# Kernel tuning notes

Hardware: AMD Instinct MI355X
Metric: run time of the kernel (lower is better)

The kernel has to match this reference:

```python
import math
import jax, jax.numpy as jnp
from jax import lax

D_MODEL = 1024
BATCH = 4
SEQ = 8192
DEPTH = 2

HEAD_DIM = 64
N_META = 16
BLOCK_Q = 128
N_PAD = BLOCK_Q - N_META
NEG = -1e30
SB_HEADS = (D_MODEL // 2) // HEAD_DIM
SB_W = SB_HEADS * HEAD_DIM
DIFF_HEADS = (D_MODEL // 2) // (2 * HEAD_DIM)
DIFF_W = DIFF_HEADS * 2 * HEAD_DIM
EVEN_IN = 3 * SB_W + 3 * DIFF_W
FOX_HEADS = (D_MODEL // 2) // HEAD_DIM
FOX_W = FOX_HEADS * HEAD_DIM
S5_CHANNELS = D_MODEL // 2
S5_GROUP = 16
S5_GROUPS = S5_CHANNELS // S5_GROUP
S5_STATE = 64
ODD_IN = 3 * FOX_W + FOX_HEADS + S5_CHANNELS
D_FF = -(-8 * D_MODEL // (3 * 256)) * 256
N_EVEN = (DEPTH + 1) // 2
N_ODD = DEPTH // 2


def rms_norm(x, g, eps=1e-6):
    xf = x.astype(jnp.float32)
    y = xf * lax.rsqrt(jnp.mean(xf * xf, axis=-1, keepdims=True) + eps)
    return (y * g.astype(jnp.float32)).astype(x.dtype)


def sweep_blocks(block_fn, n_pos):
    starts = jnp.arange(n_pos // BLOCK_Q, dtype=jnp.int32) * BLOCK_Q
    out = lax.map(block_fn, starts)
    nb, b, bq, h, dv = out.shape
    return jnp.transpose(out, (1, 0, 2, 3, 4)).reshape(b, nb * bq, h, dv)


def stick_breaking_attention(q, k, v):
    L = q.shape[1]
    scale = HEAD_DIM ** -0.5
    kpos = jnp.arange(L)

    def block(start):
        qb = lax.dynamic_slice_in_dim(q, start, BLOCK_Q, axis=1)
        qpos = start + jnp.arange(BLOCK_Q)
        logits = jnp.einsum('bqhd,bkhd->bhqk', qb, k).astype(jnp.float32) * scale
        mask = (kpos[None, :] < qpos[:, None]) & (kpos[None, :] >= N_PAD)
        log_beta = jax.nn.log_sigmoid(logits)
        log_1m = jnp.where(mask, jax.nn.log_sigmoid(-logits), 0.0)
        log_w = log_beta + lax.cumsum(log_1m, axis=3, reverse=True) - log_1m
        w = jnp.where(mask, jnp.exp(log_w), 0.0)
        return jnp.einsum('bhqk,bkhd->bqhd', w.astype(v.dtype), v)

    return sweep_blocks(block, L)


def differential_attention(q, k, v, lam):
    L = q.shape[1]
    scale = HEAD_DIM ** -0.5
    kpos = jnp.arange(L)

    def block(start):
        qb = lax.dynamic_slice_in_dim(q, start, BLOCK_Q, axis=1)
        qpos = start + jnp.arange(BLOCK_Q)
        logits = jnp.einsum('bqhcd,bkhcd->bhcqk', qb, k).astype(jnp.float32) * scale
        mask = (kpos[None, :] <= qpos[:, None]) & (kpos[None, :] >= N_PAD)
        p = jax.nn.softmax(jnp.where(mask, logits, NEG), axis=-1)
        w = p[:, :, 0] - lam * p[:, :, 1]
        return jnp.einsum('bhqk,bkhe->bqhe', w.astype(v.dtype), v)

    return sweep_blocks(block, L)


def forgetting_attention(q, k, v, log_f):
    L = q.shape[1]
    scale = HEAD_DIM ** -0.5
    kpos = jnp.arange(L)
    f_cum = jnp.transpose(jnp.cumsum(log_f, axis=1), (0, 2, 1))

    def block(start):
        qb = lax.dynamic_slice_in_dim(q, start, BLOCK_Q, axis=1)
        fq = lax.dynamic_slice_in_dim(f_cum, start, BLOCK_Q, axis=2)
        qpos = start + jnp.arange(BLOCK_Q)
        logits = (jnp.einsum('bqhd,bkhd->bhqk', qb, k).astype(jnp.float32) * scale
                  + fq[..., :, None] - f_cum[..., None, :])
        mask = (kpos[None, :] <= qpos[:, None]) & (kpos[None, :] >= N_PAD)
        p = jax.nn.softmax(jnp.where(mask, logits, NEG), axis=-1)
        return jnp.einsum('bhqk,bkhd->bqhd', p.astype(v.dtype), v)

    return sweep_blocks(block, L)


def s5_glu(u, lam_re, lam_im, log_dt, b_re, b_im, c_re, c_im, d_skip, w_glu, b_glu):
    bsz, L, _ = u.shape
    f32 = jnp.float32
    uf = u.astype(f32).reshape(bsz, L, S5_GROUPS, S5_GROUP)
    lre, lim = lam_re.astype(f32), lam_im.astype(f32)
    dt = jnp.exp(log_dt.astype(f32))[:, None]
    mag = jnp.exp(lre * dt)
    a_re, a_im = mag * jnp.cos(lim * dt), mag * jnp.sin(lim * dt)
    den = lre * lre + lim * lim
    g_re = ((a_re - 1.0) * lre + a_im * lim) / den
    g_im = (a_im * lre - (a_re - 1.0) * lim) / den
    br, bi = b_re.astype(f32), b_im.astype(f32)
    bb_re = g_re[..., None] * br - g_im[..., None] * bi
    bb_im = g_re[..., None] * bi + g_im[..., None] * br
    bu_re = jnp.einsum('blgh,gph->blgp', uf, bb_re)
    bu_im = jnp.einsum('blgh,gph->blgp', uf, bb_im)
    shape_a = (1, L, S5_GROUPS, S5_STATE)
    a_re_l = jnp.broadcast_to(a_re[None, None], shape_a)
    a_im_l = jnp.broadcast_to(a_im[None, None], shape_a)

    def combine(e1, e2):
        a1r, a1i, b1r, b1i = e1
        a2r, a2i, b2r, b2i = e2
        return (a2r * a1r - a2i * a1i, a2r * a1i + a2i * a1r,
                a2r * b1r - a2i * b1i + b2r, a2r * b1i + a2i * b1r + b2i)

    _, _, x_re, x_im = lax.associative_scan(combine, (a_re_l, a_im_l, bu_re, bu_im), axis=1)
    y = (jnp.einsum('blgp,ghp->blgh', x_re, c_re.astype(f32))
         - jnp.einsum('blgp,ghp->blgh', x_im, c_im.astype(f32))
         + d_skip.astype(f32) * uf).reshape(bsz, L, S5_CHANNELS)
    y = jax.nn.gelu(y)
    out = y * jax.nn.sigmoid(y @ w_glu.astype(f32) + b_glu.astype(f32))
    return out.astype(u.dtype)


def even_mixer(h, w_in, w_out, lam_q1, lam_k1, lam_q2, lam_k2, subln_g, lam_init):
    bsz, L, _ = h.shape
    proj = h @ w_in
    sb_q, sb_k, sb_v, df_q, df_k, df_v = jnp.split(
        proj, [SB_W, 2 * SB_W, 3 * SB_W, 3 * SB_W + DIFF_W, 3 * SB_W + 2 * DIFF_W], axis=-1)
    hd = (bsz, L, SB_HEADS, HEAD_DIM)
    sb = stick_breaking_attention(sb_q.reshape(hd), sb_k.reshape(hd), sb_v.reshape(hd))
    f32 = jnp.float32
    lam = (jnp.exp(jnp.sum(lam_q1.astype(f32) * lam_k1.astype(f32)))
           - jnp.exp(jnp.sum(lam_q2.astype(f32) * lam_k2.astype(f32))) + lam_init)
    dqk = (bsz, L, DIFF_HEADS, 2, HEAD_DIM)
    df = differential_attention(df_q.reshape(dqk), df_k.reshape(dqk),
                                df_v.reshape(bsz, L, DIFF_HEADS, 2 * HEAD_DIM), lam)
    df = rms_norm(df, subln_g) * (1.0 - lam_init)
    cat = jnp.concatenate([sb.reshape(bsz, L, SB_W), df.reshape(bsz, L, DIFF_W).astype(h.dtype)], axis=-1)
    return cat @ w_out


def odd_mixer(h, w_in, w_out, b_f, lam_re, lam_im, log_dt, b_re, b_im, c_re, c_im, d_skip, w_glu, b_glu):
    bsz, L, _ = h.shape
    proj = h @ w_in
    q, k, v, f_logit, u = jnp.split(
        proj, [FOX_W, 2 * FOX_W, 3 * FOX_W, 3 * FOX_W + FOX_HEADS], axis=-1)
    hd = (bsz, L, FOX_HEADS, HEAD_DIM)
    log_f = jax.nn.log_sigmoid(f_logit.astype(jnp.float32) + b_f.astype(jnp.float32))
    fox = forgetting_attention(q.reshape(hd), k.reshape(hd), v.reshape(hd), log_f)
    ssm = s5_glu(u, lam_re, lam_im, log_dt, b_re, b_im, c_re, c_im, d_skip, w_glu, b_glu)
    cat = jnp.concatenate([fox.reshape(bsz, L, FOX_W), ssm], axis=-1)
    return cat @ w_out


def swiglu(h, w_gate_up, w_down):
    g, u = jnp.split(h @ w_gate_up, 2, axis=-1)
    return (jax.nn.silu(g) * u) @ w_down


def setup_inputs(seed: int = 0) -> dict:
    key = jax.random.key(seed)
    ks = jax.random.split(key, 32)
    f32 = jnp.float32
    nrm = lambda k, s, sc: jax.random.normal(k, s, f32) * sc
    n_idx = jnp.arange(S5_STATE, dtype=f32)
    return {
        "x": nrm(ks[0], (BATCH, SEQ, D_MODEL), 1.0),
        "meta_tokens": nrm(ks[1], (N_META, D_MODEL), 1.0),
        "norm_mix_g": 1.0 + nrm(ks[2], (DEPTH, D_MODEL), 0.01),
        "norm_ffn_g": 1.0 + nrm(ks[3], (DEPTH, D_MODEL), 0.01),
        "final_norm_g": 1.0 + nrm(ks[4], (D_MODEL,), 0.01),
        "even_w_in": nrm(ks[5], (N_EVEN, D_MODEL, EVEN_IN), D_MODEL ** -0.5),
        "even_w_out": nrm(ks[6], (N_EVEN, SB_W + DIFF_W, D_MODEL), (SB_W + DIFF_W) ** -0.5),
        "diff_lam_q1": nrm(ks[7], (N_EVEN, HEAD_DIM), 0.1),
        "diff_lam_k1": nrm(ks[8], (N_EVEN, HEAD_DIM), 0.1),
        "diff_lam_q2": nrm(ks[9], (N_EVEN, HEAD_DIM), 0.1),
        "diff_lam_k2": nrm(ks[10], (N_EVEN, HEAD_DIM), 0.1),
        "diff_subln_g": 1.0 + nrm(ks[11], (N_EVEN, 2 * HEAD_DIM), 0.01),
        "odd_w_in": nrm(ks[12], (N_ODD, D_MODEL, ODD_IN), D_MODEL ** -0.5),
        "odd_w_out": nrm(ks[13], (N_ODD, FOX_W + S5_CHANNELS, D_MODEL), (FOX_W + S5_CHANNELS) ** -0.5),
        "fox_b_f": jax.random.uniform(ks[14], (N_ODD, FOX_HEADS), f32, 1.0, 4.0),
        "s5_lam_re": -0.5 + nrm(ks[15], (N_ODD, S5_GROUPS, S5_STATE), 0.01),
        "s5_lam_im": math.pi * n_idx + nrm(ks[16], (N_ODD, S5_GROUPS, S5_STATE), 0.01),
        "s5_log_dt": jax.random.uniform(ks[17], (N_ODD, S5_GROUPS), f32, math.log(1e-3), math.log(1e-1)),
        "s5_b_re": nrm(ks[18], (N_ODD, S5_GROUPS, S5_STATE, S5_GROUP), (2 * S5_GROUP) ** -0.5),
        "s5_b_im": nrm(ks[19], (N_ODD, S5_GROUPS, S5_STATE, S5_GROUP), (2 * S5_GROUP) ** -0.5),
        "s5_c_re": nrm(ks[20], (N_ODD, S5_GROUPS, S5_GROUP, S5_STATE), S5_STATE ** -0.5),
        "s5_c_im": nrm(ks[21], (N_ODD, S5_GROUPS, S5_GROUP, S5_STATE), S5_STATE ** -0.5),
        "s5_d": nrm(ks[22], (N_ODD, S5_GROUPS, S5_GROUP), 1.0),
        "s5_w_glu": nrm(ks[23], (N_ODD, S5_CHANNELS, S5_CHANNELS), S5_CHANNELS ** -0.5),
        "s5_b_glu": nrm(ks[24], (N_ODD, S5_CHANNELS), 0.01),
        "ffn_w_gate_up": nrm(ks[25], (DEPTH, D_MODEL, 2 * D_FF), D_MODEL ** -0.5),
        "ffn_w_down": nrm(ks[26], (DEPTH, D_FF, D_MODEL), D_FF ** -0.5),
    }


def reference(x, meta_tokens, norm_mix_g, norm_ffn_g, final_norm_g,
              even_w_in, even_w_out, diff_lam_q1, diff_lam_k1, diff_lam_q2, diff_lam_k2, diff_subln_g,
              odd_w_in, odd_w_out, fox_b_f, s5_lam_re, s5_lam_im, s5_log_dt, s5_b_re, s5_b_im,
              s5_c_re, s5_c_im, s5_d, s5_w_glu, s5_b_glu, ffn_w_gate_up, ffn_w_down):
    bsz = x.shape[0]
    pad = jnp.zeros((bsz, N_PAD, D_MODEL), x.dtype)
    meta = jnp.broadcast_to(meta_tokens[None].astype(x.dtype), (bsz, N_META, D_MODEL))
    h = jnp.concatenate([pad, meta, x], axis=1)
    L = h.shape[1]
    valid = (jnp.arange(L) >= N_PAD).astype(x.dtype)[None, :, None]
    for i in range(DEPTH):
        j = i // 2
        hn = rms_norm(h, norm_mix_g[i])
        if i % 2 == 0:
            lam_init = 0.8 - 0.6 * math.exp(-0.3 * i)
            mix = even_mixer(hn, even_w_in[j], even_w_out[j], diff_lam_q1[j], diff_lam_k1[j],
                             diff_lam_q2[j], diff_lam_k2[j], diff_subln_g[j], lam_init)
        else:
            mix = odd_mixer(hn, odd_w_in[j], odd_w_out[j], fox_b_f[j], s5_lam_re[j], s5_lam_im[j],
                            s5_log_dt[j], s5_b_re[j], s5_b_im[j], s5_c_re[j], s5_c_im[j], s5_d[j],
                            s5_w_glu[j], s5_b_glu[j])
        h = h + mix * valid
        h = h + swiglu(rms_norm(h, norm_ffn_g[i]), ffn_w_gate_up[i], ffn_w_down[i]) * valid
    h = rms_norm(h, final_norm_g)
    return h[:, BLOCK_Q:]
```

## Files before the change

kernel.hip:

```cpp
#include <hip/hip_runtime.h>
#include <hip/hip_cooperative_groups.h>
#include <cstdio>
#include <cstdint>
namespace cg = cooperative_groups;

#define LAS __attribute__((address_space(3)))
constexpr int DM = 1024, NBATCH = 4, SEQ = 8192, LP = 8448, PADR = 240, NMETA = 16, MROWS = NBATCH * LP;
constexpr int DFF = 2816, NW = 8, NTHR = 512;
constexpr float C2 = 0.125f * 1.4426950408889634f;
constexpr float LOG2E = 1.4426950408889634f;
constexpr float RMS_EPS = 1e-6f;
constexpr int LDS_BYTES = 147456;

constexpr size_t MiB = 1u << 20;
constexpr size_t WS_CTL = 0;
constexpr size_t WS_SSQ = 1 * MiB;
constexpr size_t WS_F = 2 * MiB;
constexpr size_t WS_S5A = 4 * MiB;
constexpr size_t WS_S5BB = 4 * MiB + 65536;
constexpr size_t WS_S5CT = 4 * MiB + 65536 + 262144;
constexpr size_t WS_W1F = 4 * MiB + 65536 + 262144 + 131072;
constexpr size_t WS_W0IN = 6 * MiB, WS_W0OUT = 12 * MiB, WS_WGU0 = 14 * MiB, WS_WDN0 = 25 * MiB, WS_W1IN = 31 * MiB, WS_WGLU = 35 * MiB, WS_W1OUT = 36 * MiB, WS_WGU1 = 38 * MiB, WS_WDN1 = 49 * MiB;
constexpr size_t WS_H = 56 * MiB;
constexpr size_t WS_HB = 188 * MiB;
// ... 216 lines not shown
            PG8_LDB(B1, 0, 1); PG8_STAGE(PG8_SB(0, 0), b2, voffB);
            PG8_BAR; PG8_WAIT_L(0); PG8_MMA(0, 1, At, B1); PG8_BAR;
            PG8_LDA(At, 0, 1); PG8_STAGE(PG8_SA(0, 0), a2, voffA);
            PG8_BAR; PG8_WAIT_L(0); PG8_MMA(1, 0, At, B0); PG8_BAR; PG8_SCHED;
            PG8_STAGE(PG8_SB(0, 1), b2 + hstep, voffB);
            PG8_WAIT_V(6); PG8_BAR; PG8_MMA(1, 1, At, B1); PG8_BAR;
            PG8_LDB(B0, 1, 0); PG8_SCHED; PG8_LDA(At, 1, 0); PG8_STAGE(PG8_SA(0, 1), a2 + hstep, voffA);
            PG8_WAIT_L(8); PG8_BAR; PG8_WAIT_L(0); PG8_MMA(0, 0, At, B0); PG8_BAR; PG8_SCHED;
            PG8_LDB(B1, 1, 1); PG8_STAGE(PG8_SB(1, 0), b3, voffB);
            PG8_BAR; PG8_WAIT_L(0); PG8_MMA(0, 1, At, B1); PG8_BAR;
            PG8_LDA(At, 1, 1); PG8_STAGE(PG8_SA(1, 0), a3, voffA);
            PG8_BAR; PG8_WAIT_L(0); PG8_MMA(1, 0, At, B0); PG8_BAR; PG8_SCHED;
            PG8_STAGE(PG8_SB(1, 1), b3 + hstep, voffB);
            PG8_WAIT_V(6); PG8_BAR; PG8_MMA(1, 1, At, B1); PG8_BAR;
            }
        }
        if constexpr (ALIGN_EPI) { if (wr == 0) PG8_BAR; }
        if constexpr (!Epi::AFTER_DRAIN) { E(acc, cur, wr, wc, fr, fq); S.done(cur); }
        if (!has_next) break;
#pragma unroll
        for (int a = 0; a < 2; ++a)
#pragma unroll
            for (int b = 0; b < 2; ++b)
#pragma unroll
                for (int m = 0; m < 4; ++m)
#pragma unroll
                    for (int n = 0; n < 2; ++n) acc[a][b][m][n] = (f32x4){0.f, 0.f, 0.f, 0.f};
        cur = nxt; cA = nA; cB = nB; ++ui;
        if constexpr (ALIGN_EPI) { if (wr == 1) PG8_BAR; }
    }
    PG8_WAIT_V(0);
    if constexpr (!ALIGN_EPI) { if (wr == 0) PG8_BAR; }
    PG8_BAR;
    if constexpr (Epi::AFTER_DRAIN) { E.fused(acc, cur, wr, wc, fr, fq, lds, wid, lane); S.done(cur); }
#undef PG8_SA
#undef PG8_SB
#undef PG8_STAGE
#undef PG8_LDA
#undef PG8_LDB
#undef PG8_MMA
#undef PG8_WAIT_V
#undef PG8_WAIT_L
#undef PG8_BAR
#undef PG8_SCHED
}
}
namespace att {
constexpr int KROW = 144, KBUF = 64 * KROW;
constexpr int VBUF = 16384;
constexpr int L_K = 0, L_V = 2 * KBUF, L_BIAS = L_V + 2 * VBUF, L_FLAG = L_BIAS + 2 * 64 * 4, L_MISC = L_FLAG + 64, L_END = L_MISC + 64;
__device__ __forceinline__ int crow(int r, int hi) { return (r & 3) + 8 * (r >> 2) + 4 * hi; }
__device__ __forceinline__ unsigned cvtpk(float lo, float hi) { unsigned r; asm volatile("v_cvt_pk_bf16_f32 %0, %1, %2" : "=v"(r) : "v"(lo), "v"(hi)); return r; }

struct Args { const bf16_t* qkv; int pitch; int rowb; int u; int qcol, kcol, vcol; const float* F; };

template <int MODE, int NDV, bool BIAS>
__device__ __forceinline__ void run(LAS unsigned char* lds, const Args& a, f32x16 (&o)[NDV], float& l_out) {
    int tid_l = threadIdx.x; asm volatile("" : "+v"(tid_l));
    const int tid = tid_l, lane = tid & 63, w = __builtin_amdgcn_readfirstlane(tid >> 6), r32 = lane & 31, hi = lane >> 5;
    const int qmin = 256 * a.u + 32 * w, qpos = qmin + r32;
    constexpr int NV = NDV / 2;
    bf16x8 qf[4];
    { const bf16_t* qp = a.qkv + (size_t)(a.rowb + qpos) * a.pitch + a.qcol + 8 * hi;
#pragma unroll
      for (int d0 = 0; d0 < 4; ++d0) qf[d0] = *(const bf16x8*)(qp + 16 * d0); }
    const int kr = tid >> 3, kc = tid & 7;
    const bf16_t* kg = a.qkv + (size_t)(a.rowb + kr) * a.pitch + a.kcol + 8 * kc;
    const unsigned klds = kr * KROW + kc * 16;
    const bf16_t* vg[NV]; unsigned vlds[NV];
#pragma unroll
    for (int j = 0; j < NV; ++j) {
        int vr, ch; if (NDV == 2) { vr = tid >> 3; ch = tid & 7; } else { vr = (tid >> 4) + 32 * j; ch = tid & 15; }
        vg[j] = a.qkv + (size_t)(a.rowb + vr) * a.pitch + a.vcol + 8 * ch;
        vlds[j] = (vr >> 3) * (NDV * 512) + (ch >> 2) * 512 + (vr & 7) * 64 + (ch & 3) * 16;
    }
    const size_t tstride = (size_t)64 * a.pitch;
    float fq0 = 0.f; if (BIAS) fq0 = a.F[256 * a.u];
    const int ntile = 4 * a.u + 1;
#define ATT_TILE(i) (MODE == 0 ? (4 * a.u + 3 - (i)) : (3 + (i)))
    u32x4 kreg, vreg[NV]; float breg = 0.f;
#define ATT_LOAD(kt) do { kreg = *(const u32x4*)(kg + (size_t)(kt) * tstride); _Pragma("unroll") for (int j_ = 0; j_ < NV; ++j_) vreg[j_] = *(const u32x4*)(vg[j_] + (size_t)(kt) * tstride); \
        if (BIAS) { if (tid < 64) breg = (fq0 - a.F[64 * (kt) + tid]) * LOG2E; } } while (0)
#define ATT_WRITE(b) do { *(LAS u32x4*)(lds + L_K + (b) * KBUF + klds) = kreg; _Pragma("unroll") for (int j_ = 0; j_ < NV; ++j_) *(LAS u32x4*)(lds + L_V + (b) * VBUF + vlds[j_]) = vreg[j_]; \
        if (BIAS) { if (tid < 64) *(LAS float*)(lds + L_BIAS + (b) * 256 + tid * 4) = breg; } } while (0)
#pragma unroll
    for (int c = 0; c < NDV; ++c)
#pragma unroll
        for (int r = 0; r < 16; ++r) o[c][r] = 0.f;
    float mrun = -1e30f, lrun = 0.f, carry = 0.f;
    const unsigned vlane = 64 * (4 * hi + ((lane & 15) >> 2)) + 32 * ((lane >> 4) & 1) + 8 * (lane & 3);
    ATT_LOAD(ATT_TILE(0)); ATT_WRITE(0);
    __syncthreads();
    for (int i = 0; i < ntile; ++i) {
        const int kt = ATT_TILE(i), buf = i & 1;
        if (i + 1 < ntile) ATT_LOAD(ATT_TILE(i + 1));
        const int tlo = 64 * kt;
        const bool skip = (MODE == 0) ? (tlo >= qmin + 31) : (tlo > qmin + 31);
        if (!skip) {
            const bool needmask = (kt == 3) || ((MODE == 0) ? (tlo + 63 >= qmin) : (tlo + 63 > qmin));
            const LAS unsigned char* kb = lds + L_K + buf * KBUF + r32 * KROW + 16 * hi;
            f32x16 x[2];
#pragma unroll
            for (int xt = 0; xt < 2; ++xt) {
                if (BIAS) {
                    const LAS float* bp = (const LAS float*)(lds + L_BIAS + buf * 256) + 32 * xt + 4 * hi;
#pragma unroll
                    for (int g = 0; g < 4; ++g) { const f32x4 bv = *(const LAS f32x4*)(bp + 8 * g); x[xt][4 * g] = bv[0]; x[xt][4 * g + 1] = bv[1]; x[xt][4 * g + 2] = bv[2]; x[xt][4 * g + 3] = bv[3]; }
                } else {
#pragma unroll
                    for (int r = 0; r < 16; ++r) x[xt][r] = 0.f;
                }
#pragma unroll
                for (int d0 = 0; d0 < 4; ++d0) { const bf16x8 kf = *(const LAS bf16x8*)(kb + xt * 32 * KROW + 32 * d0); x[xt] = __builtin_amdgcn_mfma_f32_32x32x16_bf16(kf, qf[d0], x[xt], 0, 0, 0); }
            }
            unsigned pk[4][4];
            if (MODE == 1) {
                if (needmask) {
#pragma unroll
                    for (int xt = 0; xt < 2; ++xt)
#pragma unroll
                        for (int r = 0; r < 16; ++r) { const int kvp = tlo + 32 * xt + crow(r, hi); if (kvp > qpos || kvp < PADR) x[xt][r] = -1e30f; }
                }
                float mx = x[0][0];
#pragma unroll
                for (int r = 1; r < 16; ++r) mx = fmaxf(mx, x[0][r]);
#pragma unroll
                for (int r = 0; r < 16; ++r) mx = fmaxf(mx, x[1][r]);
                mx = fmaxf(mx, __shfl_xor(mx, 32));
                const float mnew = fmaxf(mrun, mx), alpha = fexp2(mrun - mnew); mrun = mnew;
                float ps = 0.f;
#pragma unroll
                for (int xt = 0; xt < 2; ++xt)
#pragma unroll
                    for (int r = 0; r < 16; ++r) { const float pv = fexp2(x[xt][r] - mnew); x[xt][r] = pv; ps += pv; }
                lrun = lrun * alpha + ps;
                if (__any(alpha != 1.0f)) {
#pragma unroll
                    for (int c = 0; c < NDV; ++c)
#pragma unroll
                        for (int r = 0; r < 16; ++r) o[c][r] *= alpha;
                }
            } else {
#pragma unroll
                for (int xt = 1; xt >= 0; --xt) {
                    float lm[16], G[4], Gp[4];
#pragma unroll
                    for (int r = 0; r < 16; ++r) {
                        const float z = x[xt][r], sp = fmaxf(z, 0.f) + flog2(1.0f + fexp2(-fabsf(z)));
                        bool valid = true;
                        if (needmask) { const int kvp = tlo + 32 * xt + crow(r, hi); valid = (kvp < qpos) && (kvp >= PADR); }
                        lm[r] = valid ? -sp : 0.f;
                        x[xt][r] = valid ? (z - sp) : -1e30f;
                    }
#pragma unroll
                    for (int g = 0; g < 4; ++g) { G[g] = (lm[4 * g] + lm[4 * g + 1]) + (lm[4 * g + 2] + lm[4 * g + 3]); Gp[g] = __shfl_xor(G[g], 32); }
                    float runv = carry;
#pragma unroll
                    for (int g = 3; g >= 0; --g) {
                        const float g1 = hi ? G[g] : Gp[g], g0 = hi ? Gp[g] : G[g];
                        const float sg = hi ? runv : (runv + g1);
                        const float c3 = sg, c2 = c3 + lm[4 * g + 3], c1 = c2 + lm[4 * g + 2], c0 = c1 + lm[4 * g + 1];
                        x[xt][4 * g + 3] = fexp2(x[xt][4 * g + 3] + c3); x[xt][4 * g + 2] = fexp2(x[xt][4 * g + 2] + c2);
                        x[xt][4 * g + 1] = fexp2(x[xt][4 * g + 1] + c1); x[xt][4 * g] = fexp2(x[xt][4 * g] + c0);
                        runv = runv + (g1 + g0);
                    }
                    carry = runv;
                }
            }
#pragma unroll
            for (int ks = 0; ks < 4; ++ks)
#pragma unroll
                for (int j = 0; j < 4; ++j) pk[ks][j] = cvtpk(x[ks >> 1][8 * (ks & 1) + 2 * j], x[ks >> 1][8 * (ks & 1) + 2 * j + 1]);
            const LAS unsigned char* vb = lds + L_V + buf * VBUF + vlane;
#pragma unroll
            for (int ks = 0; ks < 4; ++ks) {
                asm volatile("" ::: "memory");
                bf16x8 pb; { u32x4 t4 = {pk[ks][0], pk[ks][1], pk[ks][2], pk[ks][3]}; pb = __builtin_bit_cast(bf16x8, t4); }
#pragma unroll
                for (int c = 0; c < NDV; ++c) {
                    const v4i16_t lo = __builtin_amdgcn_ds_read_tr16_b64_v4i16((LAS v4i16_t*)(vb + (2 * ks) * (NDV * 512) + 512 * c));
                    const v4i16_t hh = __builtin_amdgcn_ds_read_tr16_b64_v4i16((LAS v4i16_t*)(vb + (2 * ks + 1) * (NDV * 512) + 512 * c));
                    const bf16x8 va = {lo[0], lo[1], lo[2], lo[3], hh[0], hh[1], hh[2], hh[3]};
                    o[c] = __builtin_amdgcn_mfma_f32_32x32x16_bf16(va, pb, o[c], 0, 0, 0);
                }
            }
        }
        if (MODE == 0) { const int ok = __all(carry < -160.0f) ? 1 : 0; if (lane == 0) *(LAS int*)(lds + L_FLAG + (buf * 8 + w) * 4) = ok; }
        if (i + 1 < ntile) ATT_WRITE(buf ^ 1);
        __syncthreads();
        if (MODE == 0) {
            const LAS int* fl = (const LAS int*)(lds + L_FLAG + buf * 32);
            const int all = fl[0] & fl[1] & fl[2] & fl[3] & fl[4] & fl[5] & fl[6] & fl[7];
            if (all) break;
        }
    }
    __syncthreads();
    l_out = lrun + __shfl_xor(lrun, 32);
#undef ATT_TILE
#undef ATT_LOAD
#undef ATT_WRITE
}
}
struct Params { const float* in[27]; float* out; unsigned char* ws; int ph_lo, ph_hi; };

__device__ __forceinline__ float log_sigmoid_f(float x) { return -(fmaxf(-x, 0.f) + log1pf(expf(-fabsf(x)))); }
__device__ __forceinline__ float gelu_tanh_f(float x) { const float z = 0.7978845608028654f * (x + 0.044715f * x * x * x); const float t = 1.0f - 2.0f / (__expf(2.0f * z) + 1.0f); return 0.5f * x * (1.0f + t); }

__device__ __forceinline__ void map_col(int kind, int n, int& dr, float& sc) {
    sc = 1.0f; dr = n;
    if (kind == 1) { if (n < 512 || (n >= 1536 && n < 2048)) sc = C2; }
    else if (kind == 2) { if (n < 512) sc = C2; else if (n >= 1536 && n < 1544) dr = -1; else if (n >= 1544) dr = n - 8; }
    else if (kind == 3) { if (n < 2816) dr = 8 * (n >> 2) + (n & 3); else { const int j = n - 2816; dr = 8 * (j >> 2) + 4 + (j & 3); } }
}
__device__ __forceinline__ void transpose_item(const float* W, int K, int N, const float* gk, bf16_t* WT, int kind, LAS float* scr, int item, int lane) {
    const int nblk = (N + 31) / 32, kb = item / nblk, nb = item % nblk, k0 = 64 * kb, n0 = 32 * nb;
#pragma unroll 8
    for (int i = 0; i < 32; ++i) { const int kk = 2 * i + (lane >> 5), n = n0 + (lane & 31);
        float v = 0.f; if (n < N) { v = W[(size_t)(k0 + kk) * N + n]; if (gk) v *= gk[k0 + kk]; }
        scr[kk * 33 + (lane & 31)] = v; }
    asm volatile("s_waitcnt lgkmcnt(0)" ::: "memory");
    const int c = lane & 7;
#pragma unroll
    for (int j = 0; j < 4; ++j) { const int nl = (lane >> 3) + 8 * j, n = n0 + nl;
        if (n < N) { int dr; float sc; map_col(kind, n, dr, sc);
            if (dr >= 0) { const LAS float* s = scr + (8 * c) * 33 + nl;
                u32x4 o; o.x = pk2(s[0 * 33] * sc, s[1 * 33] * sc); o.y = pk2(s[2 * 33] * sc, s[3 * 33] * sc); o.z = pk2(s[4 * 33] * sc, s[5 * 33] * sc); o.w = pk2(s[6 * 33] * sc, s[7 * 33] * sc);
                *(u32x4*)(WT + (size_t)dr * K + k0 + 8 * c) = o; } } }
    asm volatile("s_waitcnt lgkmcnt(0)" ::: "memory");
}

template <bool FINAL>
__device__ __forceinline__ void s5_item(const Params& p, LAS unsigned char* wl  , int item, int lane) {
    const int g = item & 31, bc = item >> 5, c = bc % 132, b = bc / 132;
    const unsigned char* ws = p.ws;
    const bf16_t* qkv = (const bf16_t*)(ws + WS_QKV);
    const float* a_re_p = (const float*)(ws + WS_S5A); const float* a_im_p = a_re_p + 2048;
    const float* bbr = (const float*)(ws + WS_S5BB); const float* bbi = bbr + 2048 * 16;
    float2* E = (float2*)(ws + WS_E);
    const int gp = g * 64 + lane;
    const float ar = a_re_p[gp], ai = a_im_p[gp];
    LAS float* ub = (LAS float*)wl;
    { const size_t row = (size_t)b * LP + 64 * c + lane; const u32x4* up = (const u32x4*)(qkv + row * 2048 + 1536 + 16 * g);
      const u32x4 u0 = up[0], u1 = up[1];
// ... 6 lines not shown
      for (int q = 0; q < 4; ++q) { const f32x4 vr = pr[q], vi = pi[q];
#pragma unroll
          for (int e = 0; e < 4; ++e) { br[4 * q + e] = vr[e]; bi[4 * q + e] = vi[e]; } } }
    float xr = 0.f, xi = 0.f;
    if (FINAL) {
        float pr_ = ar, pi_ = ai;
#pragma unroll
        for (int s = 0; s < 6; ++s) { const float nr = pr_ * pr_ - pi_ * pi_, ni = 2.0f * pr_ * pi_; pr_ = nr; pi_ = ni; }
        const float2* Eb = E + ((size_t)b * 132 * 32 + g) * 64 + lane;
        for (int cc = 0; cc < c; ++cc) { const float2 e = Eb[(size_t)cc * 32 * 64]; const float nr = pr_ * xr - pi_ * xi + e.x, ni = pr_ * xi + pi_ * xr + e.y; xr = nr; xi = ni; }
    }
    asm volatile("s_waitcnt lgkmcnt(0)" ::: "memory");
    bf16x8 cf[4];
    float dsk = 0.f;
    if (FINAL) {
        const bf16_t* ct = (const bf16_t*)(ws + WS_S5CT) + ((size_t)g * 16 + (lane & 15)) * 128 + 8 * (lane >> 4);
#pragma unroll
        for (int ks = 0; ks < 4; ++ks) cf[ks] = *(const bf16x8*)(ct + 32 * ks);
        dsk = p.in[22][g * 16 + (lane & 15)];
    }
    LAS bf16_t* X = (LAS bf16_t*)(wl + 4096);
#pragma unroll 1
    for (int sub = 0; sub < 2; ++sub) {
#pragma unroll 4
        for (int tt = 0; tt < 32; ++tt) {
            const LAS f32x4* ur = (const LAS f32x4*)(ub + (32 * sub + tt) * 16);
            float sr = 0.f, si = 0.f;
#pragma unroll
            for (int q = 0; q < 4; ++q) { const f32x4 uv = ur[q];
#pragma unroll
                for (int e = 0; e < 4; ++e) { sr += uv[e] * br[4 * q + e]; si += uv[e] * bi[4 * q + e]; } }
            const float nr = ar * xr - ai * xi + sr, ni = ar * xi + ai * xr + si; xr = nr; xi = ni;
            if (FINAL) { X[tt * 136 + lane] = (bf16_t)f2bf(xr); X[tt * 136 + 64 + lane] = (bf16_t)f2bf(xi); }
        }
        if (FINAL) {
            asm volatile("s_waitcnt lgkmcnt(0)" ::: "memory");
            bf16_t* Y = (bf16_t*)(ws + WS_Y);
#pragma unroll
            for (int mb = 0; mb < 2; ++mb) {
                f32x4 acc = {0.f, 0.f, 0.f, 0.f};
#pragma unroll
                for (int ks = 0; ks < 4; ++ks) { const bf16x8 af = *(const LAS bf16x8*)((const LAS unsigned char*)X + (16 * mb + (lane & 15)) * 272 + 64 * ks + 16 * (lane >> 4));
                    acc = __builtin_amdgcn_mfma_f32_16x16x32_bf16(af, cf[ks], acc, 0, 0, 0); }
#pragma unroll
                for (int i2 = 0; i2 < 4; ++i2) { const int t = 32 * sub + 16 * mb + 4 * (lane >> 4) + i2;
                    const float yv = acc[i2] + dsk * ub[t * 16 + (lane & 15)];
                    Y[((size_t)b * LP + 64 * c + t) * 512 + 16 * g + (lane & 15)] = (bf16_t)f2bf(gelu_tanh_f(yv)); }
            }
            asm volatile("s_waitcnt lgkmcnt(0)" ::: "memory");
        }
    }
    if (!FINAL) E[((size_t)(b * 132 + c) * 32 + g) * 64 + lane] = make_float2(xr, xi);
}
__global__ void __launch_bounds__(NTHR, 2) mega_fwd(Params p) {
    extern __shared__ __attribute__((aligned(16))) unsigned char lds_raw[];
    LAS unsigned char* lds = (LAS unsigned char*)lds_raw;
    cg::grid_group grid = cg::this_grid();
    const int tid = threadIdx.x, lane = tid & 63, wave = __builtin_amdgcn_readfirstlane(tid >> 6);
    const int G = gridDim.x, gw = blockIdx.x * NW + wave, NGW = G * NW;
    unsigned char* ws = p.ws;
    unsigned* ctl = (unsigned*)(ws + WS_CTL);
    float* ssq = (float*)(ws + WS_SSQ);
    float* Fb = (float*)(ws + WS_F);
    float* H = (float*)(ws + WS_H);
    bf16_t* HB = (bf16_t*)(ws + WS_HB);
    bf16_t* QKV = (bf16_t*)(ws + WS_QKV);
    bf16_t* CAT = (bf16_t*)((unsigned char*)p.out + DO_CAT);
    float* STASH = (float*)((unsigned char*)p.out + DO_STASH);
    const int lo = p.ph_lo, hi_ph = p.ph_hi;
#ifndef PHMASK
#define PHMASK 0x3fff
#endif
#define IN(k) (((PHMASK >> (k)) & 1) && lo <= (k) && (k) < hi_ph)
#define SEAM(k) do { if (IN(k) && IN((k) + 1)) grid.sync(); } while (0)

    if (IN(0)) {
        if (blockIdx.x == 0 && tid < 256) ctl[tid] = 0u;
        for (int i = blockIdx.x * NTHR + tid; i < 3 * MROWS; i += G * NTHR) ssq[MROWS + i] = 0.f;
        for (int row = gw; row < MROWS; row += NGW) {
            const int b = row / LP, pos = row % LP;
            f32x4 v[4]; float s = 0.f;
            if (pos < PADR) {
#pragma unroll
                for (int j = 0; j < 4; ++j) v[j] = (f32x4){0.f, 0.f, 0.f, 0.f};
            } else {
                const float* src = (pos < 256) ? (p.in[1] + (size_t)(pos - PADR) * DM) : (p.in[0] + ((size_t)b * SEQ + (pos - 256)) * DM);
#pragma unroll
                for (int j = 0; j < 4; ++j) { v[j] = ((const f32x4*)src)[lane + 64 * j]; s += (v[j][0] * v[j][0] + v[j][1] * v[j][1]) + (v[j][2] * v[j][2] + v[j][3] * v[j][3]); }
            }
            s = wave_sum(s);
#pragma unroll
            for (int j = 0; j < 4; ++j) { ((f32x4*)(H + (size_t)row * DM))[lane + 64 * j] = v[j];
                u32x2 w; w.x = pk2(v[j][0], v[j][1]); w.y = pk2(v[j][2], v[j][3]); ((u32x2*)(HB + (size_t)row * DM))[lane + 64 * j] = w; }
            if (lane == 0) ssq[row] = s;
        }
        {
            LAS float* scr = (LAS float*)(lds + wave * 16384);
            const float* nmg = p.in[2]; const float* nfg = p.in[3];
            constexpr int I0 = 16 * 96, I1 = 16 * 32, I2 = 16 * 176, I3 = 44 * 32, I4 = 16 * 65, I5 = 8 * 16, I6 = 16 * 32, I7 = 16 * 176, I8 = 44 * 32;
            constexpr int NIT = I0 + I1 + I2 + I3 + I4 + I5 + I6 + I7 + I8;
            for (int it = gw; it < NIT; it += NGW) {
                int r = it;
                if (r < I0) { transpose_item(p.in[5], 1024, 3072, nmg, (bf16_t*)(ws + WS_W0IN), 1, scr, r, lane); continue; } r -= I0;
                if (r < I1) { transpose_item(p.in[6], 1024, 1024, nullptr, (bf16_t*)(ws + WS_W0OUT), 0, scr, r, lane); continue; } r -= I1;
                if (r < I2) { transpose_item(p.in[25], 1024, 5632, nfg, (bf16_t*)(ws + WS_WGU0), 3, scr, r, lane); continue; } r -= I2;
                if (r < I3) { transpose_item(p.in[26], 2816, 1024, nullptr, (bf16_t*)(ws + WS_WDN0), 0, scr, r, lane); continue; } r -= I3;
                if (r < I4) { transpose_item(p.in[12], 1024, 2056, nmg + 1024, (bf16_t*)(ws + WS_W1IN), 2, scr, r, lane); continue; } r -= I4;
                if (r < I5) { transpose_item(p.in[23], 512, 512, nullptr, (bf16_t*)(ws + WS_WGLU), 0, scr, r, lane); continue; } r -= I5;
                if (r < I6) { transpose_item(p.in[13], 1024, 1024, nullptr, (bf16_t*)(ws + WS_W1OUT), 0, scr, r, lane); continue; } r -= I6;
                if (r < I7) { transpose_item(p.in[25] + (size_t)1024 * 5632, 1024, 5632, nfg + 1024, (bf16_t*)(ws + WS_WGU1), 3, scr, r, lane); continue; } r -= I7;
                transpose_item(p.in[26] + (size_t)2816 * 1024, 2816, 1024, nullptr, (bf16_t*)(ws + WS_WDN1), 0, scr, r, lane);
            }
        }
        for (int i = blockIdx.x * NTHR + tid; i < 2048; i += G * NTHR) {
            const int g = i >> 6;
            const float lre = p.in[15][i], lim = p.in[16][i], dt = expf(p.in[17][g]);
            const float mag = expf(lre * dt), are = mag * cosf(lim * dt), aim = mag * sinf(lim * dt), den = lre * lre + lim * lim;
            const float gre = ((are - 1.0f) * lre + aim * lim) / den, gim = (aim * lre - (are - 1.0f) * lim) / den;
            float* ap = (float*)(ws + WS_S5A); ap[i] = are; ap[2048 + i] = aim;
            float* bbr = (float*)(ws + WS_S5BB); float* bbi = bbr + 2048 * 16;
            for (int h = 0; h < 16; ++h) { const float br = p.in[18][i * 16 + h], bi = p.in[19][i * 16 + h]; bbr[i * 16 + h] = gre * br - gim * bi; bbi[i * 16 + h] = gre * bi + gim * br; }
        }
        for (int i = blockIdx.x * NTHR + tid; i < 32 * 16 * 128; i += G * NTHR) {
            const int pp = i & 127, gh = i >> 7;
            const float v = (pp < 64) ? p.in[20][gh * 64 + pp] : -p.in[21][gh * 64 + (pp - 64)];
            ((bf16_t*)(ws + WS_S5CT))[i] = (bf16_t)f2bf(v);
        }
        for (int i = blockIdx.x * NTHR + tid; i < 8 * 1024; i += G * NTHR) {
            const int j = i >> 10, k = i & 1023;
            ((float*)(ws + WS_W1F))[i] = p.in[12][(size_t)k * 2056 + 1536 + j] * p.in[2][1024 + k];
        }
    }
    SEAM(0);

    if (IN(1)) {
        pg8::Gemm g{HB, (const bf16_t*)(ws + WS_W0IN), MROWS, 3072, 1024}; pg8::StaticOrder S; S.init(MROWS, 3072, G, (int)blockIdx.x);
        pg8::EpiScaleBf16 E{QKV, 3072, ssq};
        pg8::gemm_phase<pg8::EpiScaleBf16, pg8::StaticOrder, true, true>(lds, g, S, E);
    }
    SEAM(1);

    if (IN(2)) {
        float lam;
        { const float a1 = wave_sum(p.in[7][lane] * p.in[8][lane]), a2 = wave_sum(p.in[9][lane] * p.in[10][lane]); lam = expf(a1) - expf(a2) + 0.2f; }
        constexpr int NDIFF = 16 * 33, NSB = 32 * 33;
        LAS int* misc = (LAS int*)(lds + att::L_MISC);
        for (;;) {
            if (tid == 0) misc[0] = (int)atomicAdd(ctl + 0, 1u);
            __syncthreads();
            const int idx = misc[0];
            __syncthreads();
            if (idx >= NDIFF + NSB) break;
            if (idx < NDIFF) {
#ifndef NO_DIFF
                const int u = 32 - idx / 16, bh = idx % 16, b = bh >> 2, hd = bh & 3;
                const int r32 = lane & 31, hi = lane >> 5;
                f32x4* st = (f32x4*)(STASH + ((size_t)blockIdx.x * NTHR + tid) * 64);
#pragma unroll 1
                for (int comp = 0; comp < 2; ++comp) {
                    att::Args a{QKV, 3072, b * LP, u, 1536 + hd * 128 + comp * 64, 2048 + hd * 128 + comp * 64, 2560 + hd * 128, nullptr};
                    f32x16 o[4]; float l;
                    att::run<1, 4, false>(lds, a, o, l);
                    const float inv = 1.0f / l;
                    if (comp == 0) {
#pragma unroll
                        for (int c = 0; c < 4; ++c)
#pragma unroll
                            for (int g4 = 0; g4 < 4; ++g4) st[c * 4 + g4] = (f32x4){o[c][4 * g4] * inv, o[c][4 * g4 + 1] * inv, o[c][4 * g4 + 2] * inv, o[c][4 * g4 + 3] * inv};
                    } else {
                        float ss = 0.f;
#pragma unroll
                        for (int c = 0; c < 4; ++c)
#pragma unroll
                            for (int g4 = 0; g4 < 4; ++g4) { const f32x4 sv = st[c * 4 + g4];
#pragma unroll
                                for (int e = 0; e < 4; ++e) { const float v = sv[e] - lam * (o[c][4 * g4 + e] * inv); o[c][4 * g4 + e] = v; ss += v * v; } }
                        ss += __shfl_xor(ss, 32);
                        const float rs = 0.8f * rsqrtf(ss * (1.0f / 128.0f) + RMS_EPS);
                        const float* sg = p.in[11];
                        bf16_t* op = CAT + (size_t)(b * LP + 256 * u + 32 * wave + r32) * DM + 512 + hd * 128;
#pragma unroll
                        for (int c = 0; c < 4; ++c)
#pragma unroll
                            for (int g4 = 0; g4 < 4; ++g4) { const int dv = 32 * c + 8 * g4 + 4 * hi; const f32x4 gv = *(const f32x4*)(sg + dv);
                                u32x2 w; w.x = pk2(o[c][4 * g4] * rs * gv[0], o[c][4 * g4 + 1] * rs * gv[1]); w.y = pk2(o[c][4 * g4 + 2] * rs * gv[2], o[c][4 * g4 + 3] * rs * gv[3]);
                                *(u32x2*)(op + dv) = w; }
                    }
                }
#endif
            } else {
#ifndef NO_SB
                const int i2 = idx - NDIFF, u = 32 - i2 / 32, bh = i2 % 32, b = bh >> 3, h = bh & 7;
                const int r32 = lane & 31, hi = lane >> 5;
                att::Args a{QKV, 3072, b * LP, u, h * 64, 512 + h * 64, 1024 + h * 64, nullptr};
                f32x16 o[2]; float l;
                att::run<0, 2, false>(lds, a, o, l);
                bf16_t* op = CAT + (size_t)(b * LP + 256 * u + 32 * wave + r32) * DM + h * 64;
#pragma unroll
                for (int c = 0; c < 2; ++c)
#pragma unroll
                    for (int g4 = 0; g4 < 4; ++g4) { const int dv = 32 * c + 8 * g4 + 4 * hi;
                        u32x2 w; w.x = pk2(o[c][4 * g4], o[c][4 * g4 + 1]); w.y = pk2(o[c][4 * g4 + 2], o[c][4 * g4 + 3]); *(u32x2*)(op + dv) = w; }
#endif
            }
        }
    }
    SEAM(2);

    if (IN(3)) {
        pg8::Gemm g{CAT, (const bf16_t*)(ws + WS_W0OUT), MROWS, 1024, 1024}; pg8::StaticOrder S; S.init(MROWS, 1024, G, (int)blockIdx.x);
        pg8::EpiResid E{H, HB, ssq + MROWS};
        pg8::gemm_phase<pg8::EpiResid, pg8::StaticOrder, true, true>(lds, g, S, E);
    }
    SEAM(3);
    if (IN(4)) {
        pg8::Gemm g{HB, (const bf16_t*)(ws + WS_WGU0), MROWS, 5632, 1024}; pg8::StaticOrder S; S.init(MROWS, 5632, G, (int)blockIdx.x);
        pg8::EpiSwiGLU E{QKV, ssq + MROWS};
        pg8::gemm_phase<pg8::EpiSwiGLU, pg8::StaticOrder, true, true>(lds, g, S, E);
    }
    SEAM(4);
    if (IN(5)) {
        pg8::Gemm g{QKV, (const bf16_t*)(ws + WS_WDN0), MROWS, 1024, 2816}; pg8::StaticOrder S; S.init(MROWS, 1024, G, (int)blockIdx.x);
        pg8::EpiResid E{H, HB, ssq + 2 * MROWS};
        pg8::gemm_phase<pg8::EpiResid, pg8::StaticOrder, true, true>(lds, g, S, E);
    }
    SEAM(5);
    if (IN(6)) {
        {
            pg8::Gemm g{HB, (const bf16_t*)(ws + WS_W1IN), MROWS, 2048, 1024}; pg8::StaticOrder S; S.init(MROWS, 2048, G, (int)blockIdx.x);
            pg8::EpiScaleBf16 E{QKV, 2048, ssq + 2 * MROWS};
            pg8::gemm_phase<pg8::EpiScaleBf16, pg8::StaticOrder, true, true>(lds, g, S, E);
        }
        const float* w1f = (const float*)(ws + WS_W1F);
        for (int row = gw; row < MROWS; row += NGW) {
            const int b = row / LP, pos = row % LP;
            f32x4 v[4];
#pragma unroll
            for (int j = 0; j < 4; ++j) v[j] = ((const f32x4*)(H + (size_t)row * DM))[lane + 64 * j];
            const float rs = rsqrtf(ssq[2 * MROWS + row] * (1.0f / 1024.0f) + RMS_EPS);
            float mine = 0.f;
#pragma unroll
            for (int hh = 0; hh < 8; ++hh) {
                float d = 0.f;
#pragma unroll
                for (int j = 0; j < 4; ++j) { const f32x4 wv = ((const f32x4*)(w1f + hh * 1024))[lane + 64 * j]; d += (v[j][0] * wv[0] + v[j][1] * wv[1]) + (v[j][2] * wv[2] + v[j][3] * wv[3]); }
                d = wave_sum(d);
                if (lane == hh) mine = d;
            }
            if (lane < 8) Fb[((size_t)b * 8 + lane) * LP + pos] = log_sigmoid_f(mine * rs + p.in[14][lane]);
        }
    }
    SEAM(6);
    if (IN(7)) {
        LAS float* sc = (LAS float*)lds;
        for (int chain = blockIdx.x; chain < 32; chain += G) {
            float* Fc = Fb + (size_t)chain * LP;
            float loc[17]; float run = 0.f;
#pragma unroll
            for (int j = 0; j < 17; ++j) { const int idx = tid * 17 + j; const float v = (idx < LP) ? Fc[idx] : 0.f; run += v; loc[j] = run; }
            sc[tid] = run;
            __syncthreads();
            for (int off = 1; off < NTHR; off <<= 1) { const float v = sc[tid] + ((tid >= off) ? sc[tid - off] : 0.f); __syncthreads(); sc[tid] = v; __syncthreads(); }
            const float base = sc[tid] - run;
#pragma unroll
            for (int j = 0; j < 17; ++j) { const int idx = tid * 17 + j; if (idx < LP) Fc[idx] = base + loc[j]; }
            __syncthreads();
        }
        __syncthreads();
        for (int it = gw; it < 4 * 132 * 32; it += NGW) s5_item<false>(p, lds + 1024 * 16 + wave * 13312, it, lane);
    }
    SEAM(7);
    if (IN(8)) {
        for (int it = gw; it < 4 * 132 * 32; it += NGW) s5_item<true>(p, lds + 1024 * 16 + wave * 13312, it, lane);
        __syncthreads();
        constexpr int NFOX = 32 * 33;
        LAS int* misc = (LAS int*)(lds + att::L_MISC);
        for (;;) {
            if (tid == 0) misc[0] = (int)atomicAdd(ctl + 64, 1u);
            __syncthreads();
            const int idx = misc[0];
            __syncthreads();
            if (idx >= NFOX) break;
            const int u = 32 - idx / 32, bh = idx % 32, b = bh >> 3, h = bh & 7;
            const int r32 = lane & 31, hi = lane >> 5;
            att::Args a{QKV, 2048, b * LP, u, h * 64, 512 + h * 64, 1024 + h * 64, Fb + (size_t)bh * LP};
            f32x16 o[2]; float l;
            att::run<1, 2, true>(lds, a, o, l);
            const float inv = 1.0f / l;
            bf16_t* op = CAT + (size_t)(b * LP + 256 * u + 32 * wave + r32) * DM + h * 64;
#pragma unroll
            for (int c = 0; c < 2; ++c)
#pragma unroll
                for (int g4 = 0; g4 < 4; ++g4) { const int dv = 32 * c + 8 * g4 + 4 * hi;
                    u32x2 w; w.x = pk2(o[c][4 * g4] * inv, o[c][4 * g4 + 1] * inv); w.y = pk2(o[c][4 * g4 + 2] * inv, o[c][4 * g4 + 3] * inv); *(u32x2*)(op + dv) = w; }
        }
    }
    SEAM(8);
    if (IN(9)) {
        pg8::Gemm g{(const bf16_t*)(ws + WS_Y), (const bf16_t*)(ws + WS_WGLU), MROWS, 512, 512}; pg8::StaticOrder S; S.init(MROWS, 512, G, (int)blockIdx.x);
        pg8::EpiGLU E{(const bf16_t*)(ws + WS_Y), p.in[24], CAT};
        pg8::gemm_phase<pg8::EpiGLU, pg8::StaticOrder, true, true>(lds, g, S, E);
    }
    SEAM(9);
    if (IN(10)) {
        pg8::Gemm g{CAT, (const bf16_t*)(ws + WS_W1OUT), MROWS, 1024, 1024}; pg8::StaticOrder S; S.init(MROWS, 1024, G, (int)blockIdx.x);
        pg8::EpiResid E{H, HB, ssq + 3 * MROWS};
        pg8::gemm_phase<pg8::EpiResid, pg8::StaticOrder, true, true>(lds, g, S, E);
    }
    SEAM(10);
    if (IN(11)) {
        pg8::Gemm g{HB, (const bf16_t*)(ws + WS_WGU1), MROWS, 5632, 1024}; pg8::StaticOrder S; S.init(MROWS, 5632, G, (int)blockIdx.x);
        pg8::EpiSwiGLU E{QKV, ssq + 3 * MROWS};
        pg8::gemm_phase<pg8::EpiSwiGLU, pg8::StaticOrder, true, true>(lds, g, S, E);
    }
    SEAM(11);
    if (IN(12)) {
        pg8::Gemm g{QKV, (const bf16_t*)(ws + WS_WDN1), MROWS, 1024, 2816}; pg8::StaticOrder S; S.init(MROWS, 1024, G, (int)blockIdx.x);
        pg8::EpiResid E{H, HB, nullptr};
        pg8::gemm_phase<pg8::EpiResid, pg8::StaticOrder, true, true>(lds, g, S, E);
    }
    SEAM(12);
    if (IN(13)) {
        const float* fg = p.in[4];
        for (int r = gw; r < NBATCH * SEQ; r += NGW) {
            const int b = r / SEQ, t = r % SEQ; const size_t row = (size_t)b * LP + 256 + t;
            f32x4 v[4]; float s = 0.f;
#pragma unroll
            for (int j = 0; j < 4; ++j) { v[j] = ((const f32x4*)(H + row * DM))[lane + 64 * j]; s += (v[j][0] * v[j][0] + v[j][1] * v[j][1]) + (v[j][2] * v[j][2] + v[j][3] * v[j][3]); }
            const float rs = rsqrtf(wave_sum(s) * (1.0f / 1024.0f) + RMS_EPS);
#pragma unroll
            for (int j = 0; j < 4; ++j) { const f32x4 gv = ((const f32x4*)fg)[lane + 64 * j]; ((f32x4*)(p.out + (size_t)r * DM))[lane + 64 * j] = v[j] * rs * gv; }
        }
    }
#undef IN
#undef SEAM
}

#ifndef N_LAUNCH_MODE
#define N_LAUNCH_MODE 1
#endif
extern "C" void kernel_launch(void* const* d_in, const int* in_sizes, int n_in, void* d_out, int out_size, void* d_ws, size_t ws_size, hipStream_t stream) {
    static int grid = 0;
    if (grid == 0) {
        if (n_in != 27 || ws_size < WS_END || out_size != NBATCH * SEQ * DM) { fprintf(stderr, "kernel_launch: unexpected shapes (n_in %d, ws %zu, out %d)\n", n_in, ws_size, out_size); grid = -1; return; }
        int dev = 0, cus = 0, per_cu = 0;
        (void)hipGetDevice(&dev); (void)hipDeviceGetAttribute(&cus, hipDeviceAttributeMultiprocessorCount, dev);
        if (hipFuncSetAttribute((const void*)mega_fwd, hipFuncAttributeMaxDynamicSharedMemorySize, LDS_BYTES) != hipSuccess) { fprintf(stderr, "kernel_launch: hipFuncSetAttribute failed\n"); grid = -1; return; }
        if (hipOccupancyMaxActiveBlocksPerMultiprocessor(&per_cu, (const void*)mega_fwd, NTHR, LDS_BYTES) != hipSuccess || per_cu < 1) { fprintf(stderr, "kernel_launch: occupancy query says %d\n", per_cu); per_cu = 1; }
        (void)hipGetLastError();
        grid = cus * 1;
        if (grid <= 0) grid = 256;
    }
    if (grid < 0) return;
    Params p{};
    for (int i = 0; i < 27; ++i) p.in[i] = (const float*)d_in[i];
    p.out = (float*)d_out; p.ws = (unsigned char*)d_ws;
#if N_LAUNCH_MODE == 1
    p.ph_lo = 0; p.ph_hi = 14;
    void* args[] = {&p};
    hipError_t e = hipLaunchCooperativeKernel((const void*)mega_fwd, dim3(grid), dim3(NTHR), args, LDS_BYTES, stream);
    if (e != hipSuccess) fprintf(stderr, "cooperative launch failed: %s (grid %d)\n", hipGetErrorString(e), grid);
#else
    for (int ph = 0; ph < 14; ++ph) { p.ph_lo = ph; p.ph_hi = ph + 1; hipLaunchKernelGGL(mega_fwd, dim3(grid), dim3(NTHR), LDS_BYTES, stream, p); }
// ... 3 lines not shown
```

Baseline: 4.079 ms.

## Add bound-based early exit to forgetting attention and phase repetition macros

```diff
diff --git a/kernel.hip b/kernel.hip
--- a/kernel.hip
+++ b/kernel.hip
@@ -292,7 +292,7 @@
 __device__ __forceinline__ int crow(int r, int hi) { return (r & 3) + 8 * (r >> 2) + 4 * hi; }
 __device__ __forceinline__ unsigned cvtpk(float lo, float hi) { unsigned r; asm volatile("v_cvt_pk_bf16_f32 %0, %1, %2" : "=v"(r) : "v"(lo), "v"(hi)); return r; }
 
-struct Args { const bf16_t* qkv; int pitch; int rowb; int u; int qcol, kcol, vcol; const float* F; };
+struct Args { const bf16_t* qkv; int pitch; int rowb; int u; int qcol, kcol, vcol; const float* F; float kmax; };
 
 template <int MODE, int NDV, bool BIAS>
 __device__ __forceinline__ void run(LAS unsigned char* lds, const Args& a, f32x16 (&o)[NDV], float& l_out) {
@@ -304,6 +304,13 @@
     { const bf16_t* qp = a.qkv + (size_t)(a.rowb + qpos) * a.pitch + a.qcol + 8 * hi;
 #pragma unroll
       for (int d0 = 0; d0 < 4; ++d0) qf[d0] = *(const bf16x8*)(qp + 16 * d0); }
+    float qkb = 0.f;
+    if (BIAS) { float s2 = 0.f;
+#pragma unroll
+        for (int d0 = 0; d0 < 4; ++d0)
+#pragma unroll
+            for (int j = 0; j < 8; ++j) { const float qv = bf2f((unsigned short)qf[d0][j]); s2 += qv * qv; }
+        s2 += __shfl_xor(s2, 32); qkb = sqrtf(s2) * a.kmax * 1.001f + 1e-3f; }
     const int kr = tid >> 3, kc = tid & 7;
     const bf16_t* kg = a.qkv + (size_t)(a.rowb + kr) * a.pitch + a.kcol + 8 * kc;
     const unsigned klds = kr * KROW + kc * 16;
@@ -317,10 +324,10 @@
     const size_t tstride = (size_t)64 * a.pitch;
     float fq0 = 0.f; if (BIAS) fq0 = a.F[256 * a.u];
     const int ntile = 4 * a.u + 1;
-#define ATT_TILE(i) (MODE == 0 ? (4 * a.u + 3 - (i)) : (3 + (i)))
-    u32x4 kreg, vreg[NV]; float breg = 0.f;
+#define ATT_TILE(i) ((MODE == 0 || BIAS) ? (4 * a.u + 3 - (i)) : (3 + (i)))
+    u32x4 kreg, vreg[NV]; float breg = 0.f, ubn = 0.f;
 #define ATT_LOAD(kt) do { kreg = *(const u32x4*)(kg + (size_t)(kt) * tstride); _Pragma("unroll") for (int j_ = 0; j_ < NV; ++j_) vreg[j_] = *(const u32x4*)(vg[j_] + (size_t)(kt) * tstride); \
-        if (BIAS) { if (tid < 64) breg = (fq0 - a.F[64 * (kt) + tid]) * LOG2E; } } while (0)
+        if (BIAS) { if (tid < 64) breg = (fq0 - a.F[64 * (kt) + tid]) * LOG2E; ubn = (fq0 - a.F[64 * (kt) + 63]) * LOG2E; } } while (0)
 #define ATT_WRITE(b) do { *(LAS u32x4*)(lds + L_K + (b) * KBUF + klds) = kreg; _Pragma("unroll") for (int j_ = 0; j_ < NV; ++j_) *(LAS u32x4*)(lds + L_V + (b) * VBUF + vlds[j_]) = vreg[j_]; \
         if (BIAS) { if (tid < 64) *(LAS float*)(lds + L_BIAS + (b) * 256 + tid * 4) = breg; } } while (0)
 #pragma unroll
@@ -427,8 +434,11 @@
         }
         if (MODE == 0) { const int ok = __all(carry < -160.0f) ? 1 : 0; if (lane == 0) *(LAS int*)(lds + L_FLAG + (buf * 8 + w) * 4) = ok; }
         if (i + 1 < ntile) ATT_WRITE(buf ^ 1);
+        if (BIAS) {
+            const int ok = __all(qkb + ubn - mrun < -160.0f) ? 1 : 0; if (lane == 0) *(LAS int*)(lds + L_FLAG + (buf * 8 + w) * 4) = ok;
+        }
         __syncthreads();
-        if (MODE == 0) {
+        if (MODE == 0 || BIAS) {
             const LAS int* fl = (const LAS int*)(lds + L_FLAG + buf * 32);
             const int all = fl[0] & fl[1] & fl[2] & fl[3] & fl[4] & fl[5] & fl[6] & fl[7];
             if (all) break;
@@ -541,6 +551,30 @@
     }
     if (!FINAL) E[((size_t)(b * 132 + c) * 32 + g) * 64 + lane] = make_float2(xr, xi);
 }
+#ifndef REP1
+#define REP1 1
+#endif
+#ifndef REP2
+#define REP2 1
+#endif
+#ifndef REP4
+#define REP4 1
+#endif
+#ifndef REP6
+#define REP6 1
+#endif
+#ifndef REP7
+#define REP7 1
+#endif
+#ifndef REP8
+#define REP8 1
+#endif
+#ifndef REP9
+#define REP9 1
+#endif
+#ifndef REP11
+#define REP11 1
+#endif
 __global__ void __launch_bounds__(NTHR, 2) mega_fwd(Params p) {
     extern __shared__ __attribute__((aligned(16))) unsigned char lds_raw[];
     LAS unsigned char* lds = (LAS unsigned char*)lds_raw;
@@ -622,20 +656,20 @@
     }
     SEAM(0);
 
-    if (IN(1)) {
+    for (int rep = 0; rep < (IN(1) ? REP1 : 0); ++rep) {
         pg8::Gemm g{HB, (const bf16_t*)(ws + WS_W0IN), MROWS, 3072, 1024}; pg8::StaticOrder S; S.init(MROWS, 3072, G, (int)blockIdx.x);
         pg8::EpiScaleBf16 E{QKV, 3072, ssq};
         pg8::gemm_phase<pg8::EpiScaleBf16, pg8::StaticOrder, true, true>(lds, g, S, E);
     }
     SEAM(1);
 
-    if (IN(2)) {
+    for (int rep = 0; rep < (IN(2) ? REP2 : 0); ++rep) {
         float lam;
         { const float a1 = wave_sum(p.in[7][lane] * p.in[8][lane]), a2 = wave_sum(p.in[9][lane] * p.in[10][lane]); lam = expf(a1) - expf(a2) + 0.2f; }
         constexpr int NDIFF = 16 * 33, NSB = 32 * 33;
         LAS int* misc = (LAS int*)(lds + att::L_MISC);
         for (;;) {
-            if (tid == 0) misc[0] = (int)atomicAdd(ctl + 0, 1u);
+            if (tid == 0) misc[0] = (int)atomicAdd(ctl + rep, 1u);
             __syncthreads();
             const int idx = misc[0];
             __syncthreads();
@@ -647,7 +681,7 @@
                 f32x4* st = (f32x4*)(STASH + ((size_t)blockIdx.x * NTHR + tid) * 64);
 #pragma unroll 1
                 for (int comp = 0; comp < 2; ++comp) {
-                    att::Args a{QKV, 3072, b * LP, u, 1536 + hd * 128 + comp * 64, 2048 + hd * 128 + comp * 64, 2560 + hd * 128, nullptr};
+                    att::Args a{QKV, 3072, b * LP, u, 1536 + hd * 128 + comp * 64, 2048 + hd * 128 + comp * 64, 2560 + hd * 128, nullptr, 0.f};
                     f32x16 o[4]; float l;
                     att::run<1, 4, false>(lds, a, o, l);
                     const float inv = 1.0f / l;
@@ -681,7 +715,7 @@
 #ifndef NO_SB
                 const int i2 = idx - NDIFF, u = 32 - i2 / 32, bh = i2 % 32, b = bh >> 3, h = bh & 7;
                 const int r32 = lane & 31, hi = lane >> 5;
-                att::Args a{QKV, 3072, b * LP, u, h * 64, 512 + h * 64, 1024 + h * 64, nullptr};
+                att::Args a{QKV, 3072, b * LP, u, h * 64, 512 + h * 64, 1024 + h * 64, nullptr, 0.f};
                 f32x16 o[2]; float l;
                 att::run<0, 2, false>(lds, a, o, l);
                 bf16_t* op = CAT + (size_t)(b * LP + 256 * u + 32 * wave + r32) * DM + h * 64;
@@ -702,7 +736,7 @@
         pg8::gemm_phase<pg8::EpiResid, pg8::StaticOrder, true, true>(lds, g, S, E);
     }
     SEAM(3);
-    if (IN(4)) {
+    for (int rep = 0; rep < (IN(4) ? REP4 : 0); ++rep) {
         pg8::Gemm g{HB, (const bf16_t*)(ws + WS_WGU0), MROWS, 5632, 1024}; pg8::StaticOrder S; S.init(MROWS, 5632, G, (int)blockIdx.x);
         pg8::EpiSwiGLU E{QKV, ssq + MROWS};
         pg8::gemm_phase<pg8::EpiSwiGLU, pg8::StaticOrder, true, true>(lds, g, S, E);
@@ -714,7 +748,7 @@
         pg8::gemm_phase<pg8::EpiResid, pg8::StaticOrder, true, true>(lds, g, S, E);
     }
     SEAM(5);
-    if (IN(6)) {
+    for (int rep = 0; rep < (IN(6) ? REP6 : 0); ++rep) {
         {
             pg8::Gemm g{HB, (const bf16_t*)(ws + WS_W1IN), MROWS, 2048, 1024}; pg8::StaticOrder S; S.init(MROWS, 2048, G, (int)blockIdx.x);
             pg8::EpiScaleBf16 E{QKV, 2048, ssq + 2 * MROWS};
@@ -740,10 +774,22 @@
         }
     }
     SEAM(6);
-    if (IN(7)) {
+    for (int rep = 0; rep < (IN(7) ? REP7 : 0); ++rep) {
         LAS float* sc = (LAS float*)lds;
-        for (int chain = blockIdx.x; chain < 32; chain += G) {
+        for (int chain = blockIdx.x; chain < (rep == 0 ? 32 : 0); chain += G) {
             float* Fc = Fb + (size_t)chain * LP;
+            { float km = 0.f; const int cb = chain >> 3, ch = chain & 7;
+              for (int j = 0; j < 17; ++j) { const int idx = tid * 17 + j; if (idx < LP) { const u32x4* kp = (const u32x4*)(QKV + ((size_t)cb * LP + idx) * 2048 + 512 + ch * 64); float s2 = 0.f;
+#pragma unroll
+                  for (int q4 = 0; q4 < 8; ++q4) { const u32x4 kv = kp[q4]; const float e0 = bflo(kv.x), e1 = bfhi(kv.x), e2 = bflo(kv.y), e3 = bfhi(kv.y), e4 = bflo(kv.z), e5 = bfhi(kv.z), e6 = bflo(kv.w), e7 = bfhi(kv.w);
+                      s2 += (e0 * e0 + e1 * e1) + (e2 * e2 + e3 * e3) + (e4 * e4 + e5 * e5) + (e6 * e6 + e7 * e7); }
+                  km = fmaxf(km, s2); } }
+#pragma unroll
+              for (int o2 = 32; o2 >= 1; o2 >>= 1) km = fmaxf(km, __shfl_xor(km, o2));
+              if (lane == 0) sc[512 + wave] = km;
+              __syncthreads();
+              if (tid == 0) { float m8 = sc[512]; for (int w8 = 1; w8 < 8; ++w8) m8 = fmaxf(m8, sc[512 + w8]); ((float*)(ws + WS_CTL + 4096))[chain] = m8; }
+              __syncthreads(); }
             float loc[17]; float run = 0.f;
 #pragma unroll
             for (int j = 0; j < 17; ++j) { const int idx = tid * 17 + j; const float v = (idx < LP) ? Fc[idx] : 0.f; run += v; loc[j] = run; }
@@ -759,20 +805,20 @@
         for (int it = gw; it < 4 * 132 * 32; it += NGW) s5_item<false>(p, lds + 1024 * 16 + wave * 13312, it, lane);
     }
     SEAM(7);
-    if (IN(8)) {
+    for (int rep = 0; rep < (IN(8) ? REP8 : 0); ++rep) {
         for (int it = gw; it < 4 * 132 * 32; it += NGW) s5_item<true>(p, lds + 1024 * 16 + wave * 13312, it, lane);
         __syncthreads();
         constexpr int NFOX = 32 * 33;
         LAS int* misc = (LAS int*)(lds + att::L_MISC);
         for (;;) {
-            if (tid == 0) misc[0] = (int)atomicAdd(ctl + 64, 1u);
+            if (tid == 0) misc[0] = (int)atomicAdd(ctl + 64 + rep, 1u);
             __syncthreads();
             const int idx = misc[0];
             __syncthreads();
             if (idx >= NFOX) break;
             const int u = 32 - idx / 32, bh = idx % 32, b = bh >> 3, h = bh & 7;
             const int r32 = lane & 31, hi = lane >> 5;
-            att::Args a{QKV, 2048, b * LP, u, h * 64, 512 + h * 64, 1024 + h * 64, Fb + (size_t)bh * LP};
+            att::Args a{QKV, 2048, b * LP, u, h * 64, 512 + h * 64, 1024 + h * 64, Fb + (size_t)bh * LP, sqrtf(((const float*)(ws + WS_CTL + 4096))[bh])};
             f32x16 o[2]; float l;
             att::run<1, 2, true>(lds, a, o, l);
             const float inv = 1.0f / l;
@@ -785,7 +831,7 @@
         }
     }
     SEAM(8);
-    if (IN(9)) {
+    for (int rep = 0; rep < (IN(9) ? REP9 : 0); ++rep) {
         pg8::Gemm g{(const bf16_t*)(ws + WS_Y), (const bf16_t*)(ws + WS_WGLU), MROWS, 512, 512}; pg8::StaticOrder S; S.init(MROWS, 512, G, (int)blockIdx.x);
         pg8::EpiGLU E{(const bf16_t*)(ws + WS_Y), p.in[24], CAT};
         pg8::gemm_phase<pg8::EpiGLU, pg8::StaticOrder, true, true>(lds, g, S, E);
@@ -797,7 +843,7 @@
         pg8::gemm_phase<pg8::EpiResid, pg8::StaticOrder, true, true>(lds, g, S, E);
     }
     SEAM(10);
-    if (IN(11)) {
+    for (int rep = 0; rep < (IN(11) ? REP11 : 0); ++rep) {
         pg8::Gemm g{HB, (const bf16_t*)(ws + WS_WGU1), MROWS, 5632, 1024}; pg8::StaticOrder S; S.init(MROWS, 5632, G, (int)blockIdx.x);
         pg8::EpiSwiGLU E{QKV, ssq + 3 * MROWS};
         pg8::gemm_phase<pg8::EpiSwiGLU, pg8::StaticOrder, true, true>(lds, g, S, E);
```

Result: faster. 3.810 ms (-6.6%).
